# Optimization experiments

Hardware: AMD Instinct MI355X
Metric: run time of the kernel (lower is better)

The kernel has to match this reference:

```python
"""Hybrid streaming-encoder trunk: DEPTH pre-norm residual layers, each a single mixer sub-layer.
All four token mixers read the same RMS-normalised input through one combined input projection:
  A gated short convolution (LFM2 / Hymba short-conv style), B RWKV-7 time mixing,
  C forgetting attention (FoX) swept in 128-query blocks, D multi-scale causal pooling (PoolFormer style).
Each branch output is multiplied by its SiLU gate path, projected to D_MODEL, merged by per-channel
sigmoid gates (one per branch, computed from the input), summed, and passed through one output projection.
A final RMSNorm closes the trunk.
Input x: (BATCH, SEQ, D_MODEL) float32. Output: (BATCH, SEQ, D_MODEL).
"""
import jax, jax.numpy as jnp
from jax import lax
import numpy as np

D_MODEL = 2048
BATCH = 2
SEQ = 8192
DEPTH = 4

N_BRANCH = 4
W_BRANCH = 1024
NORM_EPS = 1e-6
CONV_WIDTH = 3
RWKV_HEAD = 64
RWKV_HEADS = W_BRANCH // RWKV_HEAD
DECAY_LORA = 64
AAA_LORA = 64
RWKV_LN_EPS = 64e-5
FOX_HEAD = 64
FOX_HEADS = W_BRANCH // FOX_HEAD
Q_BLOCK = 128
POOL_WINDOWS = (2, 4, 8, 16)
POOL_GROUPS = len(POOL_WINDOWS)
POOL_GROUP_W = W_BRANCH // POOL_GROUPS

SHIFT_W = 3 * W_BRANCH + DECAY_LORA + AAA_LORA
IN_SIZES = (
    4 * W_BRANCH,
    SHIFT_W, W_BRANCH,
    3 * W_BRANCH, FOX_HEADS, W_BRANCH,
    W_BRANCH, W_BRANCH,
    N_BRANCH * D_MODEL,
)
N_IN = sum(IN_SIZES)


def _rms_norm(x, g):
    xf = x.astype(jnp.float32)
    y = xf * lax.rsqrt(jnp.mean(xf * xf, axis=-1, keepdims=True) + NORM_EPS)
    return (y * g.astype(jnp.float32)).astype(x.dtype)


def _split(u, sizes):
    idx = [int(i) for i in np.cumsum(sizes)[:-1]]
    return jnp.split(u, idx, axis=-1)


def _short_conv_branch(u, conv_w):
    b_gate, c_gate, xv, g = _split(u, (W_BRANCH,) * 4)
    z = lax.conv_general_dilated(
        c_gate * xv, conv_w[:, None, :].astype(u.dtype), window_strides=(1,),
        padding=[(CONV_WIDTH - 1, 0)], dimension_numbers=('NWC', 'WIO', 'NWC'),
        feature_group_count=W_BRANCH)
    return b_gate * z * jax.nn.silu(g)


def _rwkv7_scan(r, decay, k, v, a, b):
    bsz, _, nh, n = r.shape
    xs = tuple(jnp.moveaxis(t, 1, 0) for t in (r, decay, k, v, a, b))

    def step(state, inp):
        r_t, w_t, k_t, v_t, a_t, b_t = inp
        sa = jnp.einsum('bhvk,bhk->bhv', state, a_t)
        state = (state * w_t[:, :, None, :] + sa[..., None] * b_t[:, :, None, :]
                 + v_t[..., None] * k_t[:, :, None, :])
        return state, jnp.einsum('bhvk,bhk->bhv', state, r_t)

    s0 = jnp.zeros((bsz, nh, n, n), jnp.float32)
    _, y = lax.scan(step, s0, xs)
    return jnp.moveaxis(y, 0, 1)


def _rwkv7_branch(u, g, mu, w0, w2, a0, a2, k_k, k_a, r_k, ln_g, ln_b):
    bsz, s, _ = u.shape
    uf = u.astype(jnp.float32)
    prev = jnp.pad(uf, ((0, 0), (1, 0), (0, 0)))[:, :-1]
    xm = uf + (prev - uf) * mu.astype(jnp.float32)
    r, k, v, wl, al = _split(xm, (W_BRANCH, W_BRANCH, W_BRANCH, DECAY_LORA, AAA_LORA))
    log_w = -jax.nn.softplus(-(w0 + jnp.einsum('bsr,rc->bsc', jnp.tanh(wl), w2))) - 0.5
    decay = jnp.exp(-jnp.exp(log_w))
    a = jax.nn.sigmoid(a0 + jnp.einsum('bsr,rc->bsc', al, a2))
    heads = lambda t: t.reshape(bsz, s, RWKV_HEADS, RWKV_HEAD)
    kk = heads(k * k_k)
    kk = kk / jnp.maximum(jnp.linalg.norm(kk, axis=-1, keepdims=True), 1e-12)
    k = k * (1.0 + (a - 1.0) * k_a)
    r, decay, k, v, a = map(heads, (r, decay, k, v, a))
    y = _rwkv7_scan(r, decay, k, v, -kk, kk * a)
    mean = jnp.mean(y, axis=-1, keepdims=True)
    var = jnp.mean(jnp.square(y - mean), axis=-1, keepdims=True)
    y = ((y - mean) * lax.rsqrt(var + RWKV_LN_EPS)).reshape(bsz, s, W_BRANCH) * ln_g + ln_b
    bonus = jnp.sum(r * k * r_k, axis=-1, keepdims=True) * v
    y = y + bonus.reshape(bsz, s, W_BRANCH)
    return y.astype(u.dtype) * jax.nn.silu(g)


def _fox_branch(qkv, f_logit, g, b_f):
    bsz, s, _ = qkv.shape
    q, k, v = [t.reshape(bsz, s, FOX_HEADS, FOX_HEAD).transpose(0, 2, 1, 3)
               for t in _split(qkv, (W_BRANCH,) * 3)]
    log_f = jax.nn.log_sigmoid(f_logit.astype(jnp.float32) + b_f.astype(jnp.float32))
    c = jnp.cumsum(log_f, axis=1).transpose(0, 2, 1)
    scale = FOX_HEAD ** -0.5
    outs = []
    for i in range(s // Q_BLOCK):
        q0, q1 = i * Q_BLOCK, (i + 1) * Q_BLOCK
        logits = jnp.einsum('bhqd,bhkd->bhqk', q[:, :, q0:q1], k[:, :, :q1]).astype(jnp.float32) * scale
        logits = logits + c[:, :, q0:q1, None] - c[:, :, None, :q1]
        causal = (q0 + jnp.arange(Q_BLOCK))[:, None] >= jnp.arange(q1)[None, :]
        p = jax.nn.softmax(jnp.where(causal, logits, -jnp.inf), axis=-1)
        outs.append(jnp.einsum('bhqk,bhkd->bhqd', p.astype(v.dtype), v[:, :, :q1]))
    o = jnp.concatenate(outs, axis=2).transpose(0, 2, 1, 3).reshape(bsz, s, W_BRANCH)
    return o * jax.nn.silu(g)


def _pool_branch(u, g, pool_w, pool_scale):
    bsz, s, _ = u.shape
    xg = u.astype(jnp.float32).reshape(bsz, s, POOL_GROUPS, POOL_GROUP_W)
    pos = jnp.arange(s)
    pooled = []
    for gi, win in enumerate(POOL_WINDOWS):
        xi = xg[:, :, gi]
        cs = jnp.cumsum(xi, axis=1)
        cs_prev = jnp.pad(cs, ((0, 0), (win, 0), (0, 0)))[:, :s]
        count = jnp.minimum(pos + 1, win).astype(jnp.float32)[None, :, None]
        pooled.append((cs - cs_prev) / count - xi)
    p = jnp.stack(pooled, axis=2)
    y = jnp.einsum('bsgc,gce->bsge', p, pool_w.astype(jnp.float32)).reshape(bsz, s, W_BRANCH) * pool_scale
    return y.astype(u.dtype) * jax.nn.silu(g)


def _hybrid_layer(x, norm_g, w_in, b_merge, conv_w, rwkv_mu, rwkv_w0, rwkv_w2, rwkv_a0, rwkv_a2,
                  rwkv_kk, rwkv_ka, rwkv_rk, rwkv_ln_g, rwkv_ln_b, fox_bf, pool_w, pool_scale,
                  w_branch, w_out):
    bsz, s, d = x.shape
    h = _rms_norm(x, norm_g)
    u = jnp.einsum('bsd,dn->bsn', h, w_in)
    a_in, b_in, b_gate, c_qkv, c_f, c_gate, d_in, d_gate, m_logit = _split(u, IN_SIZES)
    y_a = _short_conv_branch(a_in, conv_w)
    y_b = _rwkv7_branch(b_in, b_gate, rwkv_mu, rwkv_w0, rwkv_w2, rwkv_a0, rwkv_a2,
                        rwkv_kk, rwkv_ka, rwkv_rk, rwkv_ln_g, rwkv_ln_b)
    y_c = _fox_branch(c_qkv, c_f, c_gate, fox_bf)
    y_d = _pool_branch(d_in, d_gate, pool_w, pool_scale)
    ys = jnp.stack([y_a, y_b, y_c, y_d], axis=2)
    proj = jnp.einsum('bskc,kcd->bskd', ys, w_branch)
    gates = jax.nn.sigmoid(m_logit.reshape(bsz, s, N_BRANCH, d) + b_merge)
    merged = jnp.sum(gates * proj, axis=2)
    return x + jnp.einsum('bsd,de->bse', merged, w_out)


def setup_inputs(seed: int = 0) -> dict:
    key = jax.random.key(seed)
    ks = jax.random.split(key, 21)
    f32 = jnp.float32
    nrm = lambda k, shape, sc: sc * jax.random.normal(k, shape, f32)
    L, D, W = DEPTH, D_MODEL, W_BRANCH
    return {
        'x': nrm(ks[0], (BATCH, SEQ, D), 1.0),
        'norm_g': 1.0 + nrm(ks[1], (L, D), 0.02),
        'w_in': nrm(ks[2], (L, D, N_IN), D ** -0.5),
        'b_merge': nrm(ks[3], (L, N_BRANCH, D), 0.02),
        'conv_w': nrm(ks[4], (L, CONV_WIDTH, W), CONV_WIDTH ** -0.5),
        'rwkv_mu': jax.random.uniform(ks[5], (L, SHIFT_W), f32),
        'rwkv_w0': jax.random.uniform(ks[6], (L, W), f32, -3.0, 0.5),
        'rwkv_w2': nrm(ks[7], (L, DECAY_LORA, W), 0.1),
        'rwkv_a0': nrm(ks[8], (L, W), 0.1),
        'rwkv_a2': nrm(ks[9], (L, AAA_LORA, W), 0.1),
        'rwkv_kk': 0.85 + nrm(ks[10], (L, W), 0.05),
        'rwkv_ka': 1.0 + nrm(ks[11], (L, W), 0.05),
        'rwkv_rk': nrm(ks[12], (L, RWKV_HEADS, RWKV_HEAD), 0.1),
        'rwkv_ln_g': 1.0 + nrm(ks[13], (L, W), 0.02),
        'rwkv_ln_b': nrm(ks[14], (L, W), 0.02),
        'fox_bf': jax.random.uniform(ks[15], (L, FOX_HEADS), f32, 1.0, 5.0),
        'pool_w': nrm(ks[16], (L, POOL_GROUPS, POOL_GROUP_W, POOL_GROUP_W), POOL_GROUP_W ** -0.5),
        'pool_scale': 1.0 + nrm(ks[17], (L, W), 0.1),
        'w_branch': nrm(ks[18], (L, N_BRANCH, W, D), W ** -0.5),
        'w_out': nrm(ks[19], (L, D, D), D ** -0.5),
        'final_g': 1.0 + nrm(ks[20], (D,), 0.02),
    }


def reference(x, norm_g, w_in, b_merge, conv_w, rwkv_mu, rwkv_w0, rwkv_w2, rwkv_a0, rwkv_a2,
              rwkv_kk, rwkv_ka, rwkv_rk, rwkv_ln_g, rwkv_ln_b, fox_bf, pool_w, pool_scale,
              w_branch, w_out, final_g):
    for l in range(DEPTH):
        x = _hybrid_layer(x, norm_g[l], w_in[l], b_merge[l], conv_w[l], rwkv_mu[l], rwkv_w0[l],
                          rwkv_w2[l], rwkv_a0[l], rwkv_a2[l], rwkv_kk[l], rwkv_ka[l], rwkv_rk[l],
                          rwkv_ln_g[l], rwkv_ln_b[l], fox_bf[l], pool_w[l], pool_scale[l],
                          w_branch[l], w_out[l])
    return _rms_norm(x, final_g)
```

## Files before the change

### kernel.hip

```cpp
#include <hip/hip_runtime.h>
#include <hip/hip_bf16.h>
#include <cstdio>
#include <cstdint>
#include <cmath>

__device__ __forceinline__ int lane_opaque() { int r; asm volatile("v_mbcnt_lo_u32_b32 %0, -1, 0\n\tv_mbcnt_hi_u32_b32 %0, -1, %0" : "=v"(r)); return r; }
constexpr int D = 2048, BATCH = 2, SEQ = 8192, T = BATCH * SEQ, DEPTH = 4, W = 1024, NB = 4;
constexpr int NIN = 22672;
constexpr int NP = 22784;
constexpr int OA = 0, OB = 4096, OWL = 7168, OAL = 7232, OBG = 7296, OCQ = 8320, OCF = 11392, OCG = 11408, ODI = 12432, ODG = 13456, OML = 14480;
constexpr int PA = 0, PB = 4096, PGB = 7168, PQ = 8192, PK = 9216, PV = 10240, PGC = 11264, PUD = 12288, PGD = 13312, PS = 14336, PML = 14592;
constexpr float C2 = 0.125f * 1.4426950408889634f;
constexpr float LOG2E = 1.4426950408889634f;

constexpr size_t MiB = 1u << 20;
constexpr size_t O_CTL = 0;
constexpr size_t O_WTIN = 1 * MiB;
constexpr size_t O_WTBR = O_WTIN + 356 * MiB;
constexpr size_t O_WTOUT = O_WTBR + 64 * MiB;
constexpr size_t O_WTLORA = O_WTOUT + 32 * MiB;
constexpr size_t O_WD = O_WTLORA + 4 * MiB;
constexpr size_t O_H = O_WD + 32 * MiB;
constexpr size_t O_UA = O_H + 64 * MiB;
constexpr size_t O_UB = O_UA + 128 * MiB;
// ... 6 lines not shown
constexpr size_t O_GD = O_UD + 32 * MiB;
constexpr size_t O_ML = O_GD + 32 * MiB;
constexpr size_t O_S = O_ML + 256 * MiB;
constexpr size_t O_LA = O_S + 16 * MiB;
constexpr size_t O_LF = O_LA + 8 * MiB;
constexpr size_t O_CB = O_LF + 1 * MiB;
constexpr size_t O_BON = O_CB + 1 * MiB;
constexpr size_t O_WDEC = O_BON + 1 * MiB;
constexpr size_t O_ASIG = O_WDEC + 64 * MiB;
constexpr size_t O_SCN = O_ASIG + 64 * MiB;
constexpr size_t O_VS = O_SCN + 320 * MiB;
constexpr size_t O_YS = O_VS + 64 * MiB;
constexpr size_t O_Y = O_YS + 64 * MiB;
constexpr size_t O_MG = O_Y + 128 * MiB;
constexpr size_t O_MACC = O_MG + 64 * MiB;
constexpr size_t O_X = O_MACC + 64 * MiB;
constexpr size_t O_GP = O_X + 128 * MiB;
constexpr size_t O_PG = O_GP + 256 * MiB;
constexpr size_t WS_END = O_PG + 32 * MiB;

struct Params { const float* in[21]; float* out; unsigned char* ws; int ph_lo, ph_hi, li, pad; };
enum { I_X = 0, I_NG, I_WIN, I_BM, I_CW, I_MU, I_W0, I_W2, I_A0, I_A2, I_KK, I_KA, I_RK, I_LG, I_LB, I_BF, I_PW, I_PS, I_WB, I_WO, I_FG };

namespace pg8 {
#define PG8_LAS __attribute__((address_space(3)))
typedef unsigned short bf16_t;
typedef short bf16x8 __attribute__((ext_vector_type(8)));
typedef float f32x4 __attribute__((ext_vector_type(4)));
typedef unsigned u32x4 __attribute__((ext_vector_type(4)));
constexpr int BM = 256, BK = 64, HALF = 128, HTB = HALF * BK * 2  , STAGE_BYTES = 8 * HTB, NXCD = 8, WGM = 8;
// ... 8 lines not shown
struct StaticOrder {
    int nM, nN, nwg, G, c;
    __host__ __device__ void init(int M, int N, int G_, int c_) { nM = M / BM; nN = N / BM; nwg = nM * nN; G = G_; c = c_; }
    __host__ __device__ bool next(int i, Unit& u) const {
        const long L = (long)i * G + c; if (L >= nwg) return false;
        int wgid = (int)L; { const int q = nwg / NXCD, r = nwg % NXCD, xcd = wgid % NXCD, off = wgid / NXCD; wgid = (xcd < r ? xcd * (q + 1) : r * (q + 1) + (xcd - r) * q) + off; }
        const int nig = WGM * nN, gid = wgid / nig, fm = gid * WGM, gsz = (nM - fm) < WGM ? (nM - fm) : WGM;
        u.pm = fm + ((wgid % nig) % gsz); u.pn = (wgid % nig) / gsz; return true;
    }
    __device__ __forceinline__ void a_ready(const Unit&) const {}
    __device__ __forceinline__ void done(const Unit&) const {}
};

__device__ __forceinline__ unsigned cvt_pk_bf16(float lo, float hi) { unsigned r; asm volatile("v_cvt_pk_bf16_f32 %0, %1, %2" : "=v"(r) : "v"(lo), "v"(hi)); return r; }

template <class Epi, class Sched, bool ALIGN_EPI = false, bool SP2 = false>
__device__ __forceinline__ void gemm_phase(PG8_LAS unsigned char* lds, const Gemm g, const Sched& S, const Epi& E, const int wave_k) {
    int wid_o = wave_k; asm volatile("" : "+s"(wid_o));
    const int lane = lane_opaque(), wid = wid_o, tid = wid * 64 + lane,
    wr = wid >> 2, wc = wid & 3, fr = lane & 15, fq = lane >> 4;
    const int K = g.K, nt = K / BK;
    unsigned voffA[2], voffB[2];
#pragma unroll
    for (int i = 0; i < 2; ++i) { int R, C; stage_rc(tid * 16 + i * 8192, R, C); const int Rb = Epi::PERM ? ((R & ~31) + perm32(R & 31)) : R;
        voffA[i] = (unsigned)(R * K + C) * 2u; voffB[i] = (unsigned)(Rb * K + C) * 2u; }
    const size_t kstep = (size_t)(BK * 2);
    const size_t hstep = (size_t)HALF * K * 2;
    const size_t tstep = 2 * hstep;
    const unsigned ldsw = (unsigned)wid * 1024u;
    const int aoff = lds_byte(wr * 64 + fr, fq * 8), boff = lds_byte(wc * 32 + fr, fq * 8);
#define PG8_SA(b, h) (((b) * 2 + (h)) * HTB)
#define PG8_SB(b, h) ((4 + (b) * 2 + (h)) * HTB)
#define PG8_STAGE(bufoff, gbase, voff) do { _Pragma("unroll") for (int _i = 0; _i < 2; ++_i) \
        __builtin_amdgcn_global_load_lds((const unsigned*)((const char*)(gbase) + (voff)[_i]), (PG8_LAS unsigned*)(lds + (bufoff) + ldsw + _i * 8192), 16, 0, 0); } while (0)
#define PG8_LDA(dst, b, h) do { _Pragma("unroll") for (int m = 0; m < 4; ++m) _Pragma("unroll") for (int k = 0; k < 2; ++k) dst[m][k] = *(const PG8_LAS bf16x8*)(lds + PG8_SA(b, h) + aoff + m * 2048 + k * 1024); } while (0)
#define PG8_LDB(dst, b, h) do { _Pragma("unroll") for (int n = 0; n < 2; ++n) _Pragma("unroll") for (int k = 0; k < 2; ++k) dst[n][k] = *(const PG8_LAS bf16x8*)(lds + PG8_SB(b, h) + boff + n * 2048 + k * 1024); } while (0)
#define PG8_MMA(ai, bj, At, Bt) do { __builtin_amdgcn_s_setprio(1); _Pragma("unroll") for (int m = 0; m < 4; ++m) _Pragma("unroll") for (int n = 0; n < 2; ++n) _Pragma("unroll") for (int k = 0; k < 2; ++k) \
        acc[ai][bj][m][n] = __builtin_amdgcn_mfma_f32_16x16x32_bf16(Bt[n][k], At[m][k], acc[ai][bj][m][n], 0, 0, 0); __builtin_amdgcn_s_setprio(0); } while (0)
#define PG8_WAIT_V(n) asm volatile("s_waitcnt vmcnt(" #n ")" ::: "memory")
#define PG8_WAIT_L(n) asm volatile("s_waitcnt lgkmcnt(" #n ")" ::: "memory")
#define PG8_WAIT_VR(rx, n) asm volatile("s_cmp_lg_u32 %0, 0\n\ts_cbranch_scc1 1f\n\ts_waitcnt vmcnt(8)\n1:\n\ts_waitcnt vmcnt(%1)" :: "s"(rx), "n"(n) : "memory", "scc")
#define PG8_BAR __builtin_amdgcn_s_barrier()
#define PG8_SCHED __builtin_amdgcn_sched_barrier(0)
    Unit cur, nxt; int ui = 0;
    if (!S.next(0, cur)) return;
    f32x4 acc[2][2][4][2];
#pragma unroll
    for (int a = 0; a < 2; ++a)
#pragma unroll
        for (int b = 0; b < 2; ++b)
#pragma unroll
            for (int m = 0; m < 4; ++m)
#pragma unroll
                for (int n = 0; n < 2; ++n) acc[a][b][m][n] = (f32x4){0.f, 0.f, 0.f, 0.f};
    bf16x8 At[4][2], B0[2][2], B1[2][2];
    const char* cA = (const char*)g.A + (size_t)cur.pm * tstep; const char* cB = (const char*)g.Bt + (size_t)cur.pn * tstep;
    S.a_ready(cur);
    if constexpr (SP2) {
        PG8_STAGE(PG8_SB(0, 0), cB, voffB); PG8_STAGE(PG8_SB(0, 1), cB + hstep, voffB); PG8_STAGE(PG8_SA(0, 0), cA, voffA); PG8_STAGE(PG8_SA(0, 1), cA + hstep, voffA);
        if (wr == 1) PG8_BAR;
// ... 33 lines not shown
            PG8_BAR; PG8_WAIT_L(0); PG8_MMA(0, 1, At, B1); PG8_BAR;
            PG8_LDA(At, 0, 1); PG8_STAGE(PG8_SA(0, 0), a2, voffA);
            PG8_BAR; PG8_WAIT_L(0); PG8_MMA(1, 0, At, B0); PG8_BAR; PG8_SCHED;
            PG8_STAGE(PG8_SB(0, 1), b2 + hstep, voffB);
            PG8_WAIT_V(6); PG8_BAR; PG8_MMA(1, 1, At, B1); PG8_BAR;
            PG8_LDB(B0, 1, 0); PG8_SCHED; PG8_LDA(At, 1, 0); PG8_STAGE(PG8_SA(0, 1), a2 + hstep, voffA);
            PG8_WAIT_L(8); PG8_BAR; PG8_WAIT_L(0); PG8_MMA(0, 0, At, B0); PG8_BAR; PG8_SCHED;
            PG8_LDB(B1, 1, 1); PG8_STAGE(PG8_SB(1, 0), b3, voffB);
            PG8_BAR; PG8_WAIT_L(0); PG8_MMA(0, 1, At, B1); PG8_BAR;
            PG8_LDA(At, 1, 1); PG8_STAGE(PG8_SA(1, 0), a3, voffA);
            PG8_BAR; PG8_WAIT_L(0); PG8_MMA(1, 0, At, B0); PG8_BAR; PG8_SCHED;
            PG8_STAGE(PG8_SB(1, 1), b3 + hstep, voffB);
            PG8_WAIT_V(6); PG8_BAR; PG8_MMA(1, 1, At, B1); PG8_BAR;
            }
        }
        if constexpr (ALIGN_EPI) { if (wr == 0) PG8_BAR; }
        if constexpr (!Epi::AFTER_DRAIN) { E(acc, cur, wr, wc, fr, fq); S.done(cur); }
        if (!has_next) break;
#pragma unroll
        for (int a = 0; a < 2; ++a)
#pragma unroll
            for (int b = 0; b < 2; ++b)
#pragma unroll
                for (int m = 0; m < 4; ++m)
#pragma unroll
                    for (int n = 0; n < 2; ++n) acc[a][b][m][n] = (f32x4){0.f, 0.f, 0.f, 0.f};
        cur = nxt; cA = nA; cB = nB; ++ui;
        if constexpr (ALIGN_EPI) { if (wr == 1) PG8_BAR; }
    }
    PG8_WAIT_V(0);
// ... 401 lines not shown
#pragma unroll
                for (int bj = 0; bj < 2; ++bj) { const f32x4 v0 = acc[ai][bj][m][0] * sc, v1 = acc[ai][bj][m][1] * sc; u32x4 w;
                    w.x = pg8::cvt_pk_bf16(v0[0], v0[1]); w.y = pg8::cvt_pk_bf16(v0[2], v0[3]); w.z = pg8::cvt_pk_bf16(v1[0], v1[1]); w.w = pg8::cvt_pk_bf16(v1[2], v1[3]);
                    *(u32x4*)(rowp + bj * 128) = w; } }
    }
};
struct EpiML {
    static constexpr bool PERM = true, AFTER_DRAIN = false; static constexpr int NST = 16; unsigned char* ws;
    __device__ __forceinline__ void operator()(const f32x4 (&acc)[2][2][4][2], const pg8::Unit& u, int wr, int wc, int fr, int fq) const {
        const int row0 = u.pm * 256 + wr * 64 + fr; bf16_t* base = (bf16_t*)(ws + O_ML) + (u.pn + 3) * 256 + wc * 32 + 8 * fq;
#pragma unroll
        for (int ai = 0; ai < 2; ++ai)
#pragma unroll
            for (int m = 0; m < 4; ++m) { bf16_t* rowp = base + (size_t)(row0 + ai * 128 + m * 16) * 8192;
#pragma unroll
                for (int bj = 0; bj < 2; ++bj) { const f32x4 v0 = acc[ai][bj][m][0], v1 = acc[ai][bj][m][1]; u32x4 w;
                    w.x = pg8::cvt_pk_bf16(v0[0], v0[1]); w.y = pg8::cvt_pk_bf16(v0[2], v0[3]); w.z = pg8::cvt_pk_bf16(v1[0], v1[1]); w.w = pg8::cvt_pk_bf16(v1[2], v1[3]);
                    *(u32x4*)(rowp + bj * 128) = w; } }
    }
};
struct PoolOrder {
    int G, c;
    __device__ bool next(int i, pg8::Unit& u) const { const int j = i * G + c; if (j >= 256) return false; u.pm = j; u.pn = j >> 6; return true; }
    __device__ __forceinline__ void a_ready(const pg8::Unit&) const {}
    __device__ __forceinline__ void done(const pg8::Unit&) const {}
};
struct RangeOrder {
    pg8::StaticOrder S; int i0, i1;
    __device__ bool next(int i, pg8::Unit& u) const { return (i0 + i < i1) && S.next(i0 + i, u); }
    __device__ __forceinline__ void a_ready(const pg8::Unit&) const {}
    __device__ __forceinline__ void done(const pg8::Unit&) const {}
// ... 182 lines not shown
        int mode, r = it; if (r < I0) mode = 0; else if (r < I0 + I1) { mode = 1; r -= I0; } else if (r < I0 + I1 + I2) { mode = 2; r -= I0 + I1; } else { mode = 3; r -= I0 + I1 + I2; }
        const int N = (mode == 0) ? NP : (mode == 3 ? 256 : D), K = (mode == 1) ? W : (mode == 3 ? 256 : D), nb = N / 32, per = nb * (K / 64);
        const int mat = r / per, q = r % per, n0 = (q % nb) * 32, k0 = (q / nb) * 64, n4 = (lane & 7) * 4, kr = lane >> 3;
        const float* src; long ld; bf16_t* dst; int col;
        if (mode == 0) { col = win_col(n0 + n4); src = p.in[I_WIN] + (size_t)mat * D * NIN; ld = NIN; dst = (bf16_t*)(p.ws + O_WTIN) + (size_t)mat * NP * D; }
        else if (mode == 1) { src = p.in[I_WB] + (size_t)mat * W * D; ld = D; col = n0 + n4; dst = (bf16_t*)(p.ws + O_WTBR) + (size_t)mat * D * W; }
        else if (mode == 2) { src = p.in[I_WO] + (size_t)mat * D * D; ld = D; col = n0 + n4; dst = (bf16_t*)(p.ws + O_WTOUT) + (size_t)mat * D * D; }
        else { src = p.in[I_PW] + (size_t)mat * 65536; ld = 256; col = n0 + n4; dst = (bf16_t*)(p.ws + O_WD) + (size_t)mat * 65536; }
#pragma unroll
        for (int i = 0; i < 8; ++i) { const int kk = 8 * i + kr; const f32x4 v = (col >= 0) ? *(const f32x4*)(src + (size_t)(k0 + kk) * ld + col) : (f32x4){0.f, 0.f, 0.f, 0.f}; *(LAS f32x4*)(scr + kk * 36 + n4) = v; }
        asm volatile("s_waitcnt lgkmcnt(0)" ::: "memory");
        const int c = lane & 7;
#pragma unroll
        for (int j = 0; j < 4; ++j) { const int n = (lane >> 3) + 8 * j; const LAS float* sp = scr + (8 * c) * 36 + n; u32x4 o;
            o.x = pk2(sp[0 * 36], sp[1 * 36]); o.y = pk2(sp[2 * 36], sp[3 * 36]); o.z = pk2(sp[4 * 36], sp[5 * 36]); o.w = pk2(sp[6 * 36], sp[7 * 36]);
            *(u32x4*)(dst + (size_t)(n0 + n) * K + k0 + 8 * c) = o; }
        asm volatile("s_waitcnt lgkmcnt(0)" ::: "memory");
    }
    for (size_t i = gt; i < (size_t)4 * 2048 * 256; i += ngt) {
        const int k = (int)(i & 255), n = (int)((i >> 8) & 2047), l = (int)(i >> 19);
        float v = 0.f;
        if (n < 1024) { if (k < 64) v = p.in[I_W2][((size_t)l * 64 + k) * W + n]; }
        else { if (k >= 64 && k < 128) v = p.in[I_A2][((size_t)l * 64 + (k - 64)) * W + (n - 1024)]; }
        ((bf16_t*)(p.ws + O_WTLORA))[i] = f2bf(v);
    }
}
__device__ __forceinline__ void e_rmsnorm(const float* __restrict__ x, const float* __restrict__ g, bf16_t* __restrict__ h, float* __restrict__ outf, int gw, int ngw, int lane, int rend = T) {
    for (int m0 = gw; m0 < rend; m0 += 2 * ngw) {
        const int m1 = (m0 + ngw < rend) ? m0 + ngw : m0;
        const f32x4* xr0 = (const f32x4*)(x + (size_t)m0 * D); const f32x4* xr1 = (const f32x4*)(x + (size_t)m1 * D);
        f32x4 v0[8], v1[8]; float ss0 = 0.f, ss1 = 0.f;
#pragma unroll
        for (int j = 0; j < 8; ++j) { v0[j] = xr0[lane + 64 * j]; v1[j] = xr1[lane + 64 * j]; }
#pragma unroll
        for (int j = 0; j < 8; ++j) { ss0 += (v0[j].x * v0[j].x + v0[j].y * v0[j].y) + (v0[j].z * v0[j].z + v0[j].w * v0[j].w); ss1 += (v1[j].x * v1[j].x + v1[j].y * v1[j].y) + (v1[j].z * v1[j].z + v1[j].w * v1[j].w); }
        ss0 = wave_sum(ss0); ss1 = wave_sum(ss1);
        const float rs0 = rsqrtf(ss0 * (1.0f / D) + 1e-6f), rs1 = rsqrtf(ss1 * (1.0f / D) + 1e-6f);
#pragma unroll
        for (int j = 0; j < 8; ++j) {
            const f32x4 gg = ((const f32x4*)g)[lane + 64 * j];
            const f32x4 o0 = v0[j] * rs0 * gg, o1 = v1[j] * rs1 * gg;
            if (h) { u32x2 w; w.x = pk2(o0.x, o0.y); w.y = pk2(o0.z, o0.w); *(u32x2*)(h + (size_t)m0 * D + (lane + 64 * j) * 4) = w;
                     if (m1 != m0) { w.x = pk2(o1.x, o1.y); w.y = pk2(o1.z, o1.w); *(u32x2*)(h + (size_t)m1 * D + (lane + 64 * j) * 4) = w; } }
            else { ((f32x4*)(outf + (size_t)m0 * D))[lane + 64 * j] = o0; if (m1 != m0) ((f32x4*)(outf + (size_t)m1 * D))[lane + 64 * j] = o1; }
        }
    }
}
__device__ __forceinline__ void e_rmsnorm_bf(const bf16_t* __restrict__ x, const float* __restrict__ g, bf16_t* __restrict__ h, float* __restrict__ outf, int gw, int ngw, int lane, int rend = T) {
    for (int m0 = gw; m0 < rend; m0 += 2 * ngw) {
        const int m1 = (m0 + ngw < rend) ? m0 + ngw : m0;
        const u32x4* xr0 = (const u32x4*)(x + (size_t)m0 * D); const u32x4* xr1 = (const u32x4*)(x + (size_t)m1 * D);
        u32x4 r0[4], r1[4]; float v0[4][8], v1[4][8], ss0 = 0.f, ss1 = 0.f;
#pragma unroll
        for (int j = 0; j < 4; ++j) { r0[j] = xr0[lane + 64 * j]; r1[j] = xr1[lane + 64 * j]; }
#pragma unroll
        for (int j = 0; j < 4; ++j)
#pragma unroll
            for (int i = 0; i < 4; ++i) { v0[j][2 * i] = __uint_as_float(r0[j][i] << 16); v0[j][2 * i + 1] = __uint_as_float(r0[j][i] & 0xffff0000u); v1[j][2 * i] = __uint_as_float(r1[j][i] << 16); v1[j][2 * i + 1] = __uint_as_float(r1[j][i] & 0xffff0000u);
                ss0 += v0[j][2 * i] * v0[j][2 * i] + v0[j][2 * i + 1] * v0[j][2 * i + 1]; ss1 += v1[j][2 * i] * v1[j][2 * i] + v1[j][2 * i + 1] * v1[j][2 * i + 1]; }
        ss0 = wave_sum(ss0); ss1 = wave_sum(ss1);
        const float rs0 = rsqrtf(ss0 * (1.0f / D) + 1e-6f), rs1 = rsqrtf(ss1 * (1.0f / D) + 1e-6f);
#pragma unroll
        for (int j = 0; j < 4; ++j) {
            const f32x4 ga = *(const f32x4*)(g + (lane + 64 * j) * 8), gb = *(const f32x4*)(g + (lane + 64 * j) * 8 + 4);
            float o0[8], o1[8];
#pragma unroll
            for (int e = 0; e < 4; ++e) { o0[e] = v0[j][e] * rs0 * ga[e]; o0[4 + e] = v0[j][4 + e] * rs0 * gb[e]; o1[e] = v1[j][e] * rs1 * ga[e]; o1[4 + e] = v1[j][4 + e] * rs1 * gb[e]; }
            if (h) { u32x4 w; w.x = pk2(o0[0], o0[1]); w.y = pk2(o0[2], o0[3]); w.z = pk2(o0[4], o0[5]); w.w = pk2(o0[6], o0[7]); *(u32x4*)(h + (size_t)m0 * D + (lane + 64 * j) * 8) = w;
                     if (m1 != m0) { w.x = pk2(o1[0], o1[1]); w.y = pk2(o1[2], o1[3]); w.z = pk2(o1[4], o1[5]); w.w = pk2(o1[6], o1[7]); *(u32x4*)(h + (size_t)m1 * D + (lane + 64 * j) * 8) = w; } }
            else { float* p0 = outf + (size_t)m0 * D + (lane + 64 * j) * 8; *(f32x4*)p0 = (f32x4){o0[0], o0[1], o0[2], o0[3]}; *(f32x4*)(p0 + 4) = (f32x4){o0[4], o0[5], o0[6], o0[7]};
                   if (m1 != m0) { float* p1 = outf + (size_t)m1 * D + (lane + 64 * j) * 8; *(f32x4*)p1 = (f32x4){o1[0], o1[1], o1[2], o1[3]}; *(f32x4*)(p1 + 4) = (f32x4){o1[4], o1[5], o1[6], o1[7]}; } }
        }
    }
}
__device__ __forceinline__ void e1_conv(const bf16_t* __restrict__ UA, bf16_t* __restrict__ Y, const float* __restrict__ cw, size_t gt, size_t ngt) {
    for (size_t it = gt; it < (size_t)(T / 4) * 128; it += ngt) {
        const int t0 = (int)(it >> 7) * 4, c = (int)(it & 127) * 8, s0 = t0 & (SEQ - 1);
        float w0[8], w1[8], w2[8], cm2[8], cm1[8], a[8], b2[8];
#pragma unroll
        for (int i = 0; i < 8; ++i) { w0[i] = cw[c + i]; w1[i] = cw[W + c + i]; w2[i] = cw[2 * W + c + i]; cm2[i] = 0.f; cm1[i] = 0.f; }
        u32x4 vb[4], vg[4], va[4], vx[4];
#pragma unroll
        for (int j = 0; j < 4; ++j) { const size_t t = (size_t)(t0 + j); vb[j] = *(const u32x4*)(UA + t * 4096 + c); vg[j] = *(const u32x4*)(UA + t * 4096 + 3072 + c); va[j] = *(const u32x4*)(UA + t * 4096 + 1024 + c); vx[j] = *(const u32x4*)(UA + t * 4096 + 2048 + c); }
        if (s0 > 0) {
// ... 421 lines not shown
#define IDS() int wave_o = wave_k, bx_o = blockIdx.x; asm volatile("" : "+s"(wave_o), "+s"(bx_o)); const int lane = lane_opaque(), wave = wave_o, tid_ = wave * 64 + lane, gw = bx_o * NWAVES + wave; \
    const size_t gt = (size_t)bx_o * (NWAVES * 64) + tid_; (void)lane; (void)wave; (void)gw; (void)gt
#define IN(id) (lo <= (id) && (id) < hi)
#define SEAM(id) do { if ((id) + 1 < hi) xcd_barrier(bar, wave_k == 0 && lane_opaque() == 0); } while (0)
    if (IN(1)) { WSQ(); (void)ws; IDS(); p1_weights(q, lds, gw, ngw, wave, lane, gt, ngt); SEAM(1); }
    for (int l = 0; l < DEPTH; ++l) {
        const int pb = 2 + 10 * l;
#define GRP_CTR(seam_) ((unsigned*)(ws + O_CTL) + CW_GRP + ((l * 3 + (seam_)) * 64 + pmg) * 32)
#define GRP_PUB(ptr_) do { asm volatile("s_waitcnt vmcnt(0) lgkmcnt(0)" ::: "memory"); __builtin_amdgcn_s_barrier(); asm volatile("" ::: "memory"); \
            int wv_ = wave_k; asm volatile("" : "+s"(wv_)); if (wv_ == 0 && lane_opaque() == 0) { __builtin_amdgcn_fence(__ATOMIC_RELEASE, "agent"); asm volatile("s_waitcnt vmcnt(0)" ::: "memory"); __hip_atomic_fetch_add((ptr_), 1u, __ATOMIC_RELAXED, __HIP_MEMORY_SCOPE_AGENT); } } while (0)
#define GRP_POLL(ptr_, n_) do { int wv_ = wave_k; asm volatile("" : "+s"(wv_)); if (wv_ == 0) { unsigned polls_ = 0; \
                while ((unsigned)__builtin_amdgcn_readfirstlane(__hip_atomic_load((ptr_), __ATOMIC_RELAXED, __HIP_MEMORY_SCOPE_AGENT)) < (unsigned)(n_)) { if (++polls_ > (1u << 20)) break; __builtin_amdgcn_s_sleep(4); } \
                __builtin_amdgcn_fence(__ATOMIC_ACQUIRE, "agent"); asm volatile("s_waitcnt vmcnt(0)" ::: "memory"); } \
            asm volatile("s_waitcnt vmcnt(0) lgkmcnt(0)" ::: "memory"); __builtin_amdgcn_s_barrier(); asm volatile("" ::: "memory"); } while (0)
        if (IN(pb + 0)) { WSQ(); IDS(); const int pmg = 8 * (bx_o & 7) + ((bx_o >> 3) & 7), r0 = pmg * 256 + (bx_o >> 6) * 64 + wave * 8;
            if (l == 0) e_rmsnorm(q.in[I_X], p.in[I_NG] + (size_t)l * D, (bf16_t*)(ws + O_H), nullptr, r0, 1, lane, r0 + 8);
            else { { const int l_ = l; const int l = l_ - 1; GRP_POLL(GRP_CTR(1), 4); }
                   e_rmsnorm_bf((const bf16_t*)(ws + O_X), p.in[I_NG] + (size_t)l * D, (bf16_t*)(ws + O_H), nullptr, r0, 1, lane, r0 + 8); }
            GRP_PUB(GRP_CTR(2)); }
        if (IN(pb + 1)) { WSQ(); { BX(); const int pmg = 8 * (bx & 7) + ((bx >> 3) & 7); GRP_POLL(GRP_CTR(2), 4); }
            pg8::Gemm g{(const bf16_t*)(ws + O_H), (const bf16_t*)(ws + O_WTIN) + (size_t)l * NP * D, T, PML + 768, D}; pg8::StaticOrder S; BX(); S.init(T, PML + 768, G, bx);
            EpiG1 E{ws};
            pg8::gemm_phase<EpiG1, pg8::StaticOrder, false, true>(lds, g, S, E, wave_k);
            SEAM(pb + 1);
        }
        if (IN(pb + 4)) { WSQ(); IDS();
            {
                const bf16_t* Qp = (const bf16_t*)(ws + O_Q) + lane * 16; const bf16_t* Kp = (const bf16_t*)(ws + O_K) + lane * 16; unsigned* qkm = (unsigned*)(ws + O_CTL) + CW_QK + l * 64;
                volatile LAS float* qs = (volatile LAS float*)(lds + LDSCTL_OFF + 1024);
                for (int bb = 0; bb < BATCH; ++bb) { float mq = 0.f, mk = 0.f;
                    static_assert(SEQ / (256 * NWAVES) == 4, "four tokens per wave and batch");
                    u32x4 qv[4][2], kv[4][2];
#pragma unroll
// ... 40 lines not shown
                __builtin_amdgcn_fence(__ATOMIC_ACQUIRE, "agent"); asm volatile("s_waitcnt vmcnt(0)" ::: "memory"); } \
            asm volatile("s_waitcnt vmcnt(0) lgkmcnt(0)" ::: "memory"); __builtin_amdgcn_s_barrier(); asm volatile("" ::: "memory"); } while (0)
        if (IN(pb + 5)) { WSQ(); { int bx_o = blockIdx.x; asm volatile("" : "+s"(bx_o));
#define X_SIDE() do { IDS();     \
                e1_conv((const bf16_t*)(ws + O_UA), (bf16_t*)(ws + O_Y), p.in[I_CW] + (size_t)l * 3 * W, gt, ngt); \
                e1_pool((const bf16_t*)(ws + O_UD), (bf16_t*)(ws + O_PG), ((size_t)((bx_o & 63) * 16 + (tid_ >> 5)) << 7) | (size_t)((bx_o >> 6) * 32 + (tid_ & 31)), (size_t)1 << 40); \
                asm volatile("s_waitcnt vmcnt(0) lgkmcnt(0)" ::: "memory"); __builtin_amdgcn_s_barrier(); asm volatile("" ::: "memory");     \
                pg8::Gemm g2{(const bf16_t*)(ws + O_PG), (const bf16_t*)(ws + O_WD) + (size_t)l * 4 * 65536, 4 * T, 1024, 256}; PoolOrder S2{G, bx_o}; \
                EpiPool E2{ws, p.in[I_PS] + (size_t)l * W}; \
                pg8::gemm_phase<EpiPool, PoolOrder, true, true>(lds, g2, S2, E2, wave_k); } while (0)
            if (bx_o >= 240) { IDS(); POLL_GE((unsigned*)(ws + O_CTL) + CW_E2A + l * 64, G); scan_block(lds, ws + O_SCN, (bf16_t*)(ws + O_YS), bx_o - 240, wave, lane);
                if (wave == 0 && lane == 0) { __builtin_amdgcn_fence(__ATOMIC_RELEASE, "agent"); asm volatile("s_waitcnt vmcnt(0)" ::: "memory");
                    __hip_atomic_fetch_add((unsigned*)(ws + O_CTL) + CW_E3 + l * 64, 1u, __ATOMIC_RELAXED, __HIP_MEMORY_SCOPE_AGENT); }
                X_SIDE(); }
            else {
                { BX(); pg8::Gemm g{(const bf16_t*)(ws + O_H), (const bf16_t*)(ws + O_WTIN) + ((size_t)l * NP + PML + 768) * D, T, 29 * 256, D};
                  RangeOrder R; R.S.init(T, 29 * 256, 240, bx); R.i0 = 0; R.i1 = (bx >> 3) & 7; EpiML E{ws};
                  pg8::gemm_phase<EpiML, RangeOrder, false, true>(lds, g, R, E, wave_k); }
                X_SIDE();
                { BX(); pg8::Gemm g{(const bf16_t*)(ws + O_H), (const bf16_t*)(ws + O_WTIN) + ((size_t)l * NP + PML + 768) * D, T, 29 * 256, D};
                  RangeOrder R; R.S.init(T, 29 * 256, 240, bx); R.i0 = (bx >> 3) & 7; R.i1 = 64; EpiML E{ws};
                  pg8::gemm_phase<EpiML, RangeOrder, false, true>(lds, g, R, E, wave_k); }
            }
            }
            { IDS(); POLL_GE((unsigned*)(ws + O_CTL) + CW_E2A + l * 64, G);
                unsigned* qctr = (unsigned*)(ws + O_CTL) + CW_QUEUE + (l * 8) * 64;
                volatile LAS unsigned* qw = MISC + 16;
                int label = bx_o & 7, tries = 0;
                for (;;) {
                    if (wave == 0 && lane == 0) qw[0] = __hip_atomic_fetch_add(qctr + label * 64, 1u, __ATOMIC_RELAXED, __HIP_MEMORY_SCOPE_AGENT);
                    asm volatile("s_waitcnt vmcnt(0) lgkmcnt(0)" ::: "memory"); __builtin_amdgcn_s_barrier(); asm volatile("" ::: "memory");
                    const unsigned idx = qw[0];
                    asm volatile("s_waitcnt lgkmcnt(0)" ::: "memory"); __builtin_amdgcn_s_barrier(); asm volatile("" ::: "memory");
                    if (idx >= 128u) { label = (label + 1) & 7; if (++tries == 8) break; continue; }
                    const int qb = 31 - (int)(idx >> 2), bh = label + 8 * (int)(idx & 3u);
                    attn_body::attn_unit<8>(bh >> 4, bh & 15, qb, (const attn_body::bf16*)(ws + O_Q), (const attn_body::bf16*)(ws + O_K), (const attn_body::bf16*)(ws + O_V), (const float*)(ws + O_CB), (const unsigned*)(ws + O_CTL) + CW_QK + l * 64,
                                            (const attn_body::bf16*)(ws + O_GC), (attn_body::bf16*)(ws + O_Y) + (size_t)2 * T * W, (char*)lds_, wave_k);
// ... 68 lines not shown
```

Measured before the change: 9.276 ms.

## Run merge-gate input projection GEMM in FP8 with scaled MFMA

```diff
diff --git a/kernel.hip b/kernel.hip
--- a/kernel.hip
+++ b/kernel.hip
@@ -44,6 +44,8 @@
 constexpr size_t O_Y = O_YS + 64 * MiB;
 constexpr size_t O_MG = O_Y + 128 * MiB;
 constexpr size_t O_MACC = O_MG + 64 * MiB;
+constexpr size_t O_HQ = O_MACC;
+constexpr size_t O_WQ = O_WDEC;
 constexpr size_t O_X = O_MACC + 64 * MiB;
 constexpr size_t O_GP = O_X + 128 * MiB;
 constexpr size_t O_PG = O_GP + 256 * MiB;
@@ -82,7 +84,7 @@
 
 __device__ __forceinline__ unsigned cvt_pk_bf16(float lo, float hi) { unsigned r; asm volatile("v_cvt_pk_bf16_f32 %0, %1, %2" : "=v"(r) : "v"(lo), "v"(hi)); return r; }
 
-template <class Epi, class Sched, bool ALIGN_EPI = false, bool SP2 = false>
+template <class Epi, class Sched, bool ALIGN_EPI = false, bool SP2 = false, bool FP8 = false>
 __device__ __forceinline__ void gemm_phase(PG8_LAS unsigned char* lds, const Gemm g, const Sched& S, const Epi& E, const int wave_k) {
     int wid_o = wave_k; asm volatile("" : "+s"(wid_o));
     const int lane = lane_opaque(), wid = wid_o, tid = wid * 64 + lane,
@@ -103,8 +105,14 @@
         __builtin_amdgcn_global_load_lds((const unsigned*)((const char*)(gbase) + (voff)[_i]), (PG8_LAS unsigned*)(lds + (bufoff) + ldsw + _i * 8192), 16, 0, 0); } while (0)
 #define PG8_LDA(dst, b, h) do { _Pragma("unroll") for (int m = 0; m < 4; ++m) _Pragma("unroll") for (int k = 0; k < 2; ++k) dst[m][k] = *(const PG8_LAS bf16x8*)(lds + PG8_SA(b, h) + aoff + m * 2048 + k * 1024); } while (0)
 #define PG8_LDB(dst, b, h) do { _Pragma("unroll") for (int n = 0; n < 2; ++n) _Pragma("unroll") for (int k = 0; k < 2; ++k) dst[n][k] = *(const PG8_LAS bf16x8*)(lds + PG8_SB(b, h) + boff + n * 2048 + k * 1024); } while (0)
-#define PG8_MMA(ai, bj, At, Bt) do { __builtin_amdgcn_s_setprio(1); _Pragma("unroll") for (int m = 0; m < 4; ++m) _Pragma("unroll") for (int n = 0; n < 2; ++n) _Pragma("unroll") for (int k = 0; k < 2; ++k) \
-        acc[ai][bj][m][n] = __builtin_amdgcn_mfma_f32_16x16x32_bf16(Bt[n][k], At[m][k], acc[ai][bj][m][n], 0, 0, 0); __builtin_amdgcn_s_setprio(0); } while (0)
+#define PG8_MMA(ai, bj, At, Bt) do { __builtin_amdgcn_s_setprio(1); _Pragma("unroll") for (int m = 0; m < 4; ++m) _Pragma("unroll") for (int n = 0; n < 2; ++n) { \
+        if constexpr (FP8) { typedef int v8i_ __attribute__((ext_vector_type(8))); typedef int v4i_ __attribute__((ext_vector_type(4))); \
+            const v4i_ b0_ = __builtin_bit_cast(v4i_, Bt[n][0]), b1_ = __builtin_bit_cast(v4i_, Bt[n][1]), a0_ = __builtin_bit_cast(v4i_, At[m][0]), a1_ = __builtin_bit_cast(v4i_, At[m][1]); \
+            const v8i_ bb_ = {b0_[0], b0_[1], b0_[2], b0_[3], b1_[0], b1_[1], b1_[2], b1_[3]}, aa_ = {a0_[0], a0_[1], a0_[2], a0_[3], a1_[0], a1_[1], a1_[2], a1_[3]}; \
+              \
+            asm volatile("v_mfma_scale_f32_16x16x128_f8f6f4 %0, %1, %2, %0, %3, %3 op_sel_hi:[0,0,0]" : "+v"(acc[ai][bj][m][n]) : "v"(bb_), "v"(aa_), "v"(fp8_scale_)); } \
+        else { _Pragma("unroll") for (int k = 0; k < 2; ++k) acc[ai][bj][m][n] = __builtin_amdgcn_mfma_f32_16x16x32_bf16(Bt[n][k], At[m][k], acc[ai][bj][m][n], 0, 0, 0); } } \
+        __builtin_amdgcn_s_setprio(0); } while (0)
 #define PG8_WAIT_V(n) asm volatile("s_waitcnt vmcnt(" #n ")" ::: "memory")
 #define PG8_WAIT_L(n) asm volatile("s_waitcnt lgkmcnt(" #n ")" ::: "memory")
 #define PG8_WAIT_VR(rx, n) asm volatile("s_cmp_lg_u32 %0, 0\n\ts_cbranch_scc1 1f\n\ts_waitcnt vmcnt(8)\n1:\n\ts_waitcnt vmcnt(%1)" :: "s"(rx), "n"(n) : "memory", "scc")
@@ -112,6 +120,7 @@
 #define PG8_SCHED __builtin_amdgcn_sched_barrier(0)
     Unit cur, nxt; int ui = 0;
     if (!S.next(0, cur)) return;
+    int fp8_scale_ = 0x7f7f7f7f; asm volatile("" : "+v"(fp8_scale_)); (void)fp8_scale_;
     f32x4 acc[2][2][4][2];
 #pragma unroll
     for (int a = 0; a < 2; ++a)
@@ -175,6 +184,7 @@
             PG8_WAIT_V(6); PG8_BAR; PG8_MMA(1, 1, At, B1); PG8_BAR;
             }
         }
+        if constexpr (FP8) asm volatile("s_nop 15\n\ts_nop 7" ::: "memory");
         if constexpr (ALIGN_EPI) { if (wr == 0) PG8_BAR; }
         if constexpr (!Epi::AFTER_DRAIN) { E(acc, cur, wr, wc, fr, fq); S.done(cur); }
         if (!has_next) break;
@@ -606,7 +616,7 @@
 #pragma unroll
             for (int m = 0; m < 4; ++m) { bf16_t* rowp = base + (size_t)(row0 + ai * 128 + m * 16) * 8192;
 #pragma unroll
-                for (int bj = 0; bj < 2; ++bj) { const f32x4 v0 = acc[ai][bj][m][0], v1 = acc[ai][bj][m][1]; u32x4 w;
+                for (int bj = 0; bj < 2; ++bj) { const f32x4 v0 = acc[ai][bj][m][0] * (1.0f / 256.0f), v1 = acc[ai][bj][m][1] * (1.0f / 256.0f); u32x4 w;
                     w.x = pg8::cvt_pk_bf16(v0[0], v0[1]); w.y = pg8::cvt_pk_bf16(v0[2], v0[3]); w.z = pg8::cvt_pk_bf16(v1[0], v1[1]); w.w = pg8::cvt_pk_bf16(v1[2], v1[3]);
                     *(u32x4*)(rowp + bj * 128) = w; } }
     }
@@ -819,7 +829,12 @@
 #pragma unroll
         for (int j = 0; j < 4; ++j) { const int n = (lane >> 3) + 8 * j; const LAS float* sp = scr + (8 * c) * 36 + n; u32x4 o;
             o.x = pk2(sp[0 * 36], sp[1 * 36]); o.y = pk2(sp[2 * 36], sp[3 * 36]); o.z = pk2(sp[4 * 36], sp[5 * 36]); o.w = pk2(sp[6 * 36], sp[7 * 36]);
-            *(u32x4*)(dst + (size_t)(n0 + n) * K + k0 + 8 * c) = o; }
+            *(u32x4*)(dst + (size_t)(n0 + n) * K + k0 + 8 * c) = o;
+            if (mode == 0 && n0 + n >= PML + 768) {
+                int a_ = __builtin_amdgcn_cvt_pk_fp8_f32(sp[0 * 36] * 256.f, sp[1 * 36] * 256.f, 0, false); a_ = __builtin_amdgcn_cvt_pk_fp8_f32(sp[2 * 36] * 256.f, sp[3 * 36] * 256.f, a_, true);
+                int b_ = __builtin_amdgcn_cvt_pk_fp8_f32(sp[4 * 36] * 256.f, sp[5 * 36] * 256.f, 0, false); b_ = __builtin_amdgcn_cvt_pk_fp8_f32(sp[6 * 36] * 256.f, sp[7 * 36] * 256.f, b_, true);
+                u32x2 q_; q_.x = (unsigned)a_; q_.y = (unsigned)b_;
+                *(u32x2*)(p.ws + O_WQ + ((size_t)mat * (29 * 256) + (n0 + n - (PML + 768))) * D + k0 + 8 * c) = q_; } }
         asm volatile("s_waitcnt lgkmcnt(0)" ::: "memory");
     }
     for (size_t i = gt; i < (size_t)4 * 2048 * 256; i += ngt) {
@@ -830,7 +845,7 @@
         ((bf16_t*)(p.ws + O_WTLORA))[i] = f2bf(v);
     }
 }
-__device__ __forceinline__ void e_rmsnorm(const float* __restrict__ x, const float* __restrict__ g, bf16_t* __restrict__ h, float* __restrict__ outf, int gw, int ngw, int lane, int rend = T) {
+__device__ __forceinline__ void e_rmsnorm(const float* __restrict__ x, const float* __restrict__ g, bf16_t* __restrict__ h, float* __restrict__ outf, int gw, int ngw, int lane, int rend = T, unsigned char* __restrict__ hq = nullptr) {
     for (int m0 = gw; m0 < rend; m0 += 2 * ngw) {
         const int m1 = (m0 + ngw < rend) ? m0 + ngw : m0;
         const f32x4* xr0 = (const f32x4*)(x + (size_t)m0 * D); const f32x4* xr1 = (const f32x4*)(x + (size_t)m1 * D);
@@ -846,12 +861,14 @@
             const f32x4 gg = ((const f32x4*)g)[lane + 64 * j];
             const f32x4 o0 = v0[j] * rs0 * gg, o1 = v1[j] * rs1 * gg;
             if (h) { u32x2 w; w.x = pk2(o0.x, o0.y); w.y = pk2(o0.z, o0.w); *(u32x2*)(h + (size_t)m0 * D + (lane + 64 * j) * 4) = w;
-                     if (m1 != m0) { w.x = pk2(o1.x, o1.y); w.y = pk2(o1.z, o1.w); *(u32x2*)(h + (size_t)m1 * D + (lane + 64 * j) * 4) = w; } }
+                     if (hq) { int q_ = __builtin_amdgcn_cvt_pk_fp8_f32(o0.x, o0.y, 0, false); q_ = __builtin_amdgcn_cvt_pk_fp8_f32(o0.z, o0.w, q_, true); *(int*)(hq + (size_t)m0 * D + (lane + 64 * j) * 4) = q_; }
+                     if (m1 != m0) { w.x = pk2(o1.x, o1.y); w.y = pk2(o1.z, o1.w); *(u32x2*)(h + (size_t)m1 * D + (lane + 64 * j) * 4) = w;
+                         if (hq) { int q_ = __builtin_amdgcn_cvt_pk_fp8_f32(o1.x, o1.y, 0, false); q_ = __builtin_amdgcn_cvt_pk_fp8_f32(o1.z, o1.w, q_, true); *(int*)(hq + (size_t)m1 * D + (lane + 64 * j) * 4) = q_; } } }
             else { ((f32x4*)(outf + (size_t)m0 * D))[lane + 64 * j] = o0; if (m1 != m0) ((f32x4*)(outf + (size_t)m1 * D))[lane + 64 * j] = o1; }
         }
     }
 }
-__device__ __forceinline__ void e_rmsnorm_bf(const bf16_t* __restrict__ x, const float* __restrict__ g, bf16_t* __restrict__ h, float* __restrict__ outf, int gw, int ngw, int lane, int rend = T) {
+__device__ __forceinline__ void e_rmsnorm_bf(const bf16_t* __restrict__ x, const float* __restrict__ g, bf16_t* __restrict__ h, float* __restrict__ outf, int gw, int ngw, int lane, int rend = T, unsigned char* __restrict__ hq = nullptr) {
     for (int m0 = gw; m0 < rend; m0 += 2 * ngw) {
         const int m1 = (m0 + ngw < rend) ? m0 + ngw : m0;
         const u32x4* xr0 = (const u32x4*)(x + (size_t)m0 * D); const u32x4* xr1 = (const u32x4*)(x + (size_t)m1 * D);
@@ -872,7 +889,9 @@
 #pragma unroll
             for (int e = 0; e < 4; ++e) { o0[e] = v0[j][e] * rs0 * ga[e]; o0[4 + e] = v0[j][4 + e] * rs0 * gb[e]; o1[e] = v1[j][e] * rs1 * ga[e]; o1[4 + e] = v1[j][4 + e] * rs1 * gb[e]; }
             if (h) { u32x4 w; w.x = pk2(o0[0], o0[1]); w.y = pk2(o0[2], o0[3]); w.z = pk2(o0[4], o0[5]); w.w = pk2(o0[6], o0[7]); *(u32x4*)(h + (size_t)m0 * D + (lane + 64 * j) * 8) = w;
-                     if (m1 != m0) { w.x = pk2(o1[0], o1[1]); w.y = pk2(o1[2], o1[3]); w.z = pk2(o1[4], o1[5]); w.w = pk2(o1[6], o1[7]); *(u32x4*)(h + (size_t)m1 * D + (lane + 64 * j) * 8) = w; } }
+                     if (hq) { u32x2 q_; int a_ = __builtin_amdgcn_cvt_pk_fp8_f32(o0[0], o0[1], 0, false); a_ = __builtin_amdgcn_cvt_pk_fp8_f32(o0[2], o0[3], a_, true); int b_ = __builtin_amdgcn_cvt_pk_fp8_f32(o0[4], o0[5], 0, false); b_ = __builtin_amdgcn_cvt_pk_fp8_f32(o0[6], o0[7], b_, true); q_.x = (unsigned)a_; q_.y = (unsigned)b_; *(u32x2*)(hq + (size_t)m0 * D + (lane + 64 * j) * 8) = q_; }
+                     if (m1 != m0) { w.x = pk2(o1[0], o1[1]); w.y = pk2(o1[2], o1[3]); w.z = pk2(o1[4], o1[5]); w.w = pk2(o1[6], o1[7]); *(u32x4*)(h + (size_t)m1 * D + (lane + 64 * j) * 8) = w;
+                         if (hq) { u32x2 q_; int a_ = __builtin_amdgcn_cvt_pk_fp8_f32(o1[0], o1[1], 0, false); a_ = __builtin_amdgcn_cvt_pk_fp8_f32(o1[2], o1[3], a_, true); int b_ = __builtin_amdgcn_cvt_pk_fp8_f32(o1[4], o1[5], 0, false); b_ = __builtin_amdgcn_cvt_pk_fp8_f32(o1[6], o1[7], b_, true); q_.x = (unsigned)a_; q_.y = (unsigned)b_; *(u32x2*)(hq + (size_t)m1 * D + (lane + 64 * j) * 8) = q_; } } }
             else { float* p0 = outf + (size_t)m0 * D + (lane + 64 * j) * 8; *(f32x4*)p0 = (f32x4){o0[0], o0[1], o0[2], o0[3]}; *(f32x4*)(p0 + 4) = (f32x4){o0[4], o0[5], o0[6], o0[7]};
                    if (m1 != m0) { float* p1 = outf + (size_t)m1 * D + (lane + 64 * j) * 8; *(f32x4*)p1 = (f32x4){o1[0], o1[1], o1[2], o1[3]}; *(f32x4*)(p1 + 4) = (f32x4){o1[4], o1[5], o1[6], o1[7]}; } }
         }
@@ -1324,9 +1343,9 @@
                 __builtin_amdgcn_fence(__ATOMIC_ACQUIRE, "agent"); asm volatile("s_waitcnt vmcnt(0)" ::: "memory"); } \
             asm volatile("s_waitcnt vmcnt(0) lgkmcnt(0)" ::: "memory"); __builtin_amdgcn_s_barrier(); asm volatile("" ::: "memory"); } while (0)
         if (IN(pb + 0)) { WSQ(); IDS(); const int pmg = 8 * (bx_o & 7) + ((bx_o >> 3) & 7), r0 = pmg * 256 + (bx_o >> 6) * 64 + wave * 8;
-            if (l == 0) e_rmsnorm(q.in[I_X], p.in[I_NG] + (size_t)l * D, (bf16_t*)(ws + O_H), nullptr, r0, 1, lane, r0 + 8);
+            if (l == 0) e_rmsnorm(q.in[I_X], p.in[I_NG] + (size_t)l * D, (bf16_t*)(ws + O_H), nullptr, r0, 1, lane, r0 + 8, ws + O_HQ);
             else { { const int l_ = l; const int l = l_ - 1; GRP_POLL(GRP_CTR(1), 4); }
-                   e_rmsnorm_bf((const bf16_t*)(ws + O_X), p.in[I_NG] + (size_t)l * D, (bf16_t*)(ws + O_H), nullptr, r0, 1, lane, r0 + 8); }
+                   e_rmsnorm_bf((const bf16_t*)(ws + O_X), p.in[I_NG] + (size_t)l * D, (bf16_t*)(ws + O_H), nullptr, r0, 1, lane, r0 + 8, ws + O_HQ); }
             GRP_PUB(GRP_CTR(2)); }
         if (IN(pb + 1)) { WSQ(); { BX(); const int pmg = 8 * (bx & 7) + ((bx >> 3) & 7); GRP_POLL(GRP_CTR(2), 4); }
             pg8::Gemm g{(const bf16_t*)(ws + O_H), (const bf16_t*)(ws + O_WTIN) + (size_t)l * NP * D, T, PML + 768, D}; pg8::StaticOrder S; BX(); S.init(T, PML + 768, G, bx);
@@ -1397,13 +1416,13 @@
                     __hip_atomic_fetch_add((unsigned*)(ws + O_CTL) + CW_E3 + l * 64, 1u, __ATOMIC_RELAXED, __HIP_MEMORY_SCOPE_AGENT); }
                 X_SIDE(); }
             else {
-                { BX(); pg8::Gemm g{(const bf16_t*)(ws + O_H), (const bf16_t*)(ws + O_WTIN) + ((size_t)l * NP + PML + 768) * D, T, 29 * 256, D};
+                { BX(); pg8::Gemm g{(const bf16_t*)(ws + O_HQ), (const bf16_t*)(ws + O_WQ + (size_t)l * (29 * 256) * D), T, 29 * 256, D / 2};
                   RangeOrder R; R.S.init(T, 29 * 256, 240, bx); R.i0 = 0; R.i1 = (bx >> 3) & 7; EpiML E{ws};
-                  pg8::gemm_phase<EpiML, RangeOrder, false, true>(lds, g, R, E, wave_k); }
+                  pg8::gemm_phase<EpiML, RangeOrder, false, true, true>(lds, g, R, E, wave_k); }
                 X_SIDE();
-                { BX(); pg8::Gemm g{(const bf16_t*)(ws + O_H), (const bf16_t*)(ws + O_WTIN) + ((size_t)l * NP + PML + 768) * D, T, 29 * 256, D};
+                { BX(); pg8::Gemm g{(const bf16_t*)(ws + O_HQ), (const bf16_t*)(ws + O_WQ + (size_t)l * (29 * 256) * D), T, 29 * 256, D / 2};
                   RangeOrder R; R.S.init(T, 29 * 256, 240, bx); R.i0 = (bx >> 3) & 7; R.i1 = 64; EpiML E{ws};
-                  pg8::gemm_phase<EpiML, RangeOrder, false, true>(lds, g, R, E, wave_k); }
+                  pg8::gemm_phase<EpiML, RangeOrder, false, true, true>(lds, g, R, E, wave_k); }
             }
             }
             { IDS(); POLL_GE((unsigned*)(ws + O_CTL) + CW_E2A + l * 64, G);
```

Result: faster. 8.685 ms (-6.4%).
